# Optimization experiments

Measured on AMD Instinct MI355X. Metric: run time of the kernel, lower is better.

Reference implementation:

```python
"""Hybrid bidirectional encoder trunk: 4 interleaved layers (mixer pattern A, B, C, A).

Each layer:  x += 1/2 * SwiGLU_1(RMSNorm(x))        (macaron half-step FFN)
             x += Mixer_{i mod 3}(RMSNorm(x))
             x += 1/2 * SwiGLU_2(RMSNorm(x))        (macaron half-step FFN)
Mixer A: differential attention (dense, bidirectional, ALiBi, QK-norm, learned lambda, subln).
Mixer B: 2-D neighbourhood attention over the 64-wide token grid (clamped min(8,ROWS) x 16
         window, learned per-head 2-D relative position bias, QK-norm).
Mixer C: sliding-window grouped-query attention (|t-s| <= 128, banded 128-blocks, ALiBi,
         QK-norm, learned per-head sink logit).
Input x: (BATCH, SEQ, D_MODEL) float32.  Output: (BATCH, SEQ, D_MODEL).
"""
import math
import jax, jax.numpy as jnp
from jax import lax
import numpy as np

D_MODEL = 2048
BATCH = 2
SEQ = 8192
DEPTH = 4

N_MIXERS = 3
N_LAYERS_A = (DEPTH + 2) // 3
N_LAYERS_B = (DEPTH + 1) // 3
N_LAYERS_C = DEPTH // 3
HEAD_DIM = 128
D_FF = 5632
RMS_EPS = 1e-6
Q_BLOCK = 128
A_HEADS = D_MODEL // (2 * HEAD_DIM)
A_VDIM = 2 * HEAD_DIM
B_HEADS = D_MODEL // HEAD_DIM
GRID_W = 64
NA_ROWS = 8
NA_COLS = 16
C_HEADS = D_MODEL // HEAD_DIM
C_KV_HEADS = 4
C_GROUP = C_HEADS // C_KV_HEADS
C_WINDOW = 128


def rms_norm(x, g):
    x32 = x.astype(jnp.float32)
    y = x32 * lax.rsqrt(jnp.mean(x32 * x32, axis=-1, keepdims=True) + RMS_EPS)
    return (y * g.astype(jnp.float32)).astype(x.dtype)


def swiglu(x, w_gate, w_up, w_down):
    return (jax.nn.silu(x @ w_gate) * (x @ w_up)) @ w_down


def alibi_slopes(n_heads):
    return jnp.asarray(2.0 ** (-8.0 * np.arange(1, n_heads + 1) / n_heads), dtype=jnp.float32)


def diff_attention(h, w_qkv, q_gain, k_gain, lq1, lk1, lq2, lk2, subln_g, w_o, lambda_init):
    B, S, _ = h.shape
    qk_w = A_HEADS * 2 * HEAD_DIM
    q, k, v = jnp.split(h @ w_qkv, [qk_w, 2 * qk_w], axis=-1)
    q = rms_norm(q.reshape(B, S, A_HEADS, 2, HEAD_DIM), q_gain)
    k = rms_norm(k.reshape(B, S, A_HEADS, 2, HEAD_DIM), k_gain)
    v = v.reshape(B, S, A_HEADS, A_VDIM)
    lam = (jnp.exp(jnp.sum(lq1.astype(jnp.float32) * lk1.astype(jnp.float32)))
           - jnp.exp(jnp.sum(lq2.astype(jnp.float32) * lk2.astype(jnp.float32))) + lambda_init)
    slopes = alibi_slopes(A_HEADS)
    pos = jnp.arange(S)
    n_blk = S // Q_BLOCK
    scale = HEAD_DIM ** -0.5
    q_blocks = q.reshape(B, n_blk, Q_BLOCK, A_HEADS, 2, HEAD_DIM).transpose(1, 0, 2, 3, 4, 5)

    def one_block(args):
        qb, t0 = args
        t = t0 + jnp.arange(Q_BLOCK)
        dist = jnp.abs(t[:, None] - pos[None, :]).astype(jnp.float32)
        s = (jnp.einsum('bqhcd,bkhcd->bhcqk', qb, k).astype(jnp.float32) * scale
             - slopes[:, None, None, None] * dist)
        p = jax.nn.softmax(s, axis=-1)
        a = p[:, :, 0] - lam * p[:, :, 1]
        return jnp.einsum('bhqk,bkhe->bqhe', a.astype(v.dtype), v)

    o = lax.map(one_block, (q_blocks, jnp.arange(n_blk) * Q_BLOCK))
    o = o.transpose(1, 0, 2, 3, 4).reshape(B, S, A_HEADS, A_VDIM)
    o = rms_norm(o, subln_g) * (1.0 - lambda_init)
    return o.reshape(B, S, A_HEADS * A_VDIM) @ w_o


def neighbourhood_attention(h, w_qkv, q_gain, k_gain, rel_bias, w_o):
    B, S, _ = h.shape
    rows = S // GRID_W
    kr = min(NA_ROWS, rows)
    kc = NA_COLS
    q, k, v = jnp.split(h @ w_qkv, 3, axis=-1)
    q = rms_norm(q.reshape(B, rows, GRID_W, B_HEADS, HEAD_DIM), q_gain)
    k = rms_norm(k.reshape(B, rows, GRID_W, B_HEADS, HEAD_DIM), k_gain)
    v = v.reshape(B, rows, GRID_W, B_HEADS, HEAD_DIM)
    cols = np.arange(GRID_W)
    c_start = np.clip(cols - kc // 2, 0, GRID_W - kc)
    col_idx = c_start[:, None] + np.arange(kc)
    dcol = col_idx - cols[:, None] + (NA_COLS - 1)
    bias_cols = rel_bias[:, :, dcol]
    scale = HEAD_DIM ** -0.5

    def one_row(r):
        r_start = jnp.clip(r - kr // 2, 0, rows - kr)
        k_win = lax.dynamic_slice_in_dim(k, r_start, kr, axis=1)[:, :, col_idx]
        v_win = lax.dynamic_slice_in_dim(v, r_start, kr, axis=1)[:, :, col_idx]
        q_r = lax.dynamic_index_in_dim(q, r, axis=1, keepdims=False)
        drow = r_start + jnp.arange(kr) - r + (NA_ROWS - 1)
        bias = jnp.take(bias_cols, drow, axis=1).transpose(0, 2, 1, 3)
        s = (jnp.einsum('bchd,brckhd->bhcrk', q_r, k_win).astype(jnp.float32) * scale
             + bias[None].astype(jnp.float32))
        p = jax.nn.softmax(s.reshape(B, B_HEADS, GRID_W, kr * kc), axis=-1)
        p = p.reshape(B, B_HEADS, GRID_W, kr, kc)
        return jnp.einsum('bhcrk,brckhd->bchd', p.astype(v.dtype), v_win)

    o = lax.map(one_row, jnp.arange(rows))
    o = o.transpose(1, 0, 2, 3, 4).reshape(B, S, B_HEADS * HEAD_DIM)
    return o @ w_o


def window_gqa(h, w_qkv, q_gain, k_gain, sink, w_o):
    B, S, _ = h.shape
    q_w = C_HEADS * HEAD_DIM
    kv_w = C_KV_HEADS * HEAD_DIM
    q, k, v = jnp.split(h @ w_qkv, [q_w, q_w + kv_w], axis=-1)
    n_blk = S // Q_BLOCK
    q = rms_norm(q.reshape(B, n_blk, Q_BLOCK, C_KV_HEADS, C_GROUP, HEAD_DIM), q_gain)
    k = rms_norm(k.reshape(B, S, C_KV_HEADS, HEAD_DIM), k_gain)
    v = v.reshape(B, S, C_KV_HEADS, HEAD_DIM)
    pad = ((0, 0), (Q_BLOCK, Q_BLOCK), (0, 0), (0, 0))
    kp = jnp.pad(k, pad).reshape(B, n_blk + 2, Q_BLOCK, C_KV_HEADS, HEAD_DIM)
    vp = jnp.pad(v, pad).reshape(B, n_blk + 2, Q_BLOCK, C_KV_HEADS, HEAD_DIM)
    k_band = jnp.concatenate([kp[:, :-2], kp[:, 1:-1], kp[:, 2:]], axis=2)
    v_band = jnp.concatenate([vp[:, :-2], vp[:, 1:-1], vp[:, 2:]], axis=2)
    blk0 = jnp.arange(n_blk)[:, None] * Q_BLOCK
    t = blk0 + jnp.arange(Q_BLOCK)
    s_pos = blk0 - Q_BLOCK + jnp.arange(3 * Q_BLOCK)
    dist = jnp.abs(t[:, :, None] - s_pos[:, None, :])
    valid = (dist <= C_WINDOW) & (s_pos[:, None, :] >= 0) & (s_pos[:, None, :] < S)
    slopes = alibi_slopes(C_HEADS).reshape(C_KV_HEADS, C_GROUP)
    scale = HEAD_DIM ** -0.5
    s = (jnp.einsum('bnqkgd,bnskd->bkgnqs', q, k_band).astype(jnp.float32) * scale
         - slopes[:, :, None, None, None] * dist.astype(jnp.float32))
    s = jnp.where(valid, s, -jnp.inf)
    sink_l = jnp.broadcast_to(sink.astype(jnp.float32).reshape(C_KV_HEADS, C_GROUP)[None, :, :, None, None, None],
                              s.shape[:-1] + (1,))
    p = jax.nn.softmax(jnp.concatenate([s, sink_l], axis=-1), axis=-1)[..., :-1]
    o = jnp.einsum('bkgnqs,bnskd->bnqkgd', p.astype(v.dtype), v_band)
    return o.reshape(B, S, C_HEADS * HEAD_DIM) @ w_o


def setup_inputs(seed: int = 0) -> dict:
    key = jax.random.key(seed)
    keys = iter(jax.random.split(key, 40))
    f32 = jnp.float32

    def w(shape, fan_in):
        return jax.random.normal(next(keys), shape, f32) * (fan_in ** -0.5)

    def gain(shape):
        return 1.0 + 0.02 * jax.random.normal(next(keys), shape, f32)

    def small(shape, s):
        return s * jax.random.normal(next(keys), shape, f32)

    return {
        "x": jax.random.normal(next(keys), (BATCH, SEQ, D_MODEL), f32),
        "norm_ffn1": gain((DEPTH, D_MODEL)),
        "ffn1_w_gate": w((DEPTH, D_MODEL, D_FF), D_MODEL),
        "ffn1_w_up": w((DEPTH, D_MODEL, D_FF), D_MODEL),
        "ffn1_w_down": w((DEPTH, D_FF, D_MODEL), D_FF),
        "norm_mix": gain((DEPTH, D_MODEL)),
        "norm_ffn2": gain((DEPTH, D_MODEL)),
        "ffn2_w_gate": w((DEPTH, D_MODEL, D_FF), D_MODEL),
        "ffn2_w_up": w((DEPTH, D_MODEL, D_FF), D_MODEL),
        "ffn2_w_down": w((DEPTH, D_FF, D_MODEL), D_FF),
        "a_w_qkv": w((N_LAYERS_A, D_MODEL, 2 * A_HEADS * 2 * HEAD_DIM + A_HEADS * A_VDIM), D_MODEL),
        "a_q_norm": gain((N_LAYERS_A, HEAD_DIM)),
        "a_k_norm": gain((N_LAYERS_A, HEAD_DIM)),
        "a_lambda_q1": small((N_LAYERS_A, HEAD_DIM), 0.1),
        "a_lambda_k1": small((N_LAYERS_A, HEAD_DIM), 0.1),
        "a_lambda_q2": small((N_LAYERS_A, HEAD_DIM), 0.1),
        "a_lambda_k2": small((N_LAYERS_A, HEAD_DIM), 0.1),
        "a_subln": gain((N_LAYERS_A, A_VDIM)),
        "a_w_o": w((N_LAYERS_A, A_HEADS * A_VDIM, D_MODEL), A_HEADS * A_VDIM),
        "b_w_qkv": w((N_LAYERS_B, D_MODEL, 3 * B_HEADS * HEAD_DIM), D_MODEL),
        "b_q_norm": gain((N_LAYERS_B, HEAD_DIM)),
        "b_k_norm": gain((N_LAYERS_B, HEAD_DIM)),
        "b_rel_bias": small((N_LAYERS_B, B_HEADS, 2 * NA_ROWS - 1, 2 * NA_COLS - 1), 0.5),
        "b_w_o": w((N_LAYERS_B, B_HEADS * HEAD_DIM, D_MODEL), B_HEADS * HEAD_DIM),
        "c_w_qkv": w((N_LAYERS_C, D_MODEL, (C_HEADS + 2 * C_KV_HEADS) * HEAD_DIM), D_MODEL),
        "c_q_norm": gain((N_LAYERS_C, HEAD_DIM)),
        "c_k_norm": gain((N_LAYERS_C, HEAD_DIM)),
        "c_sink": small((N_LAYERS_C, C_HEADS), 1.0),
        "c_w_o": w((N_LAYERS_C, C_HEADS * HEAD_DIM, D_MODEL), C_HEADS * HEAD_DIM),
    }


def reference(x, norm_ffn1, ffn1_w_gate, ffn1_w_up, ffn1_w_down, norm_mix, norm_ffn2,
              ffn2_w_gate, ffn2_w_up, ffn2_w_down,
              a_w_qkv, a_q_norm, a_k_norm, a_lambda_q1, a_lambda_k1, a_lambda_q2, a_lambda_k2,
              a_subln, a_w_o,
              b_w_qkv, b_q_norm, b_k_norm, b_rel_bias, b_w_o,
              c_w_qkv, c_q_norm, c_k_norm, c_sink, c_w_o):
    for i in range(DEPTH):
        x = x + 0.5 * swiglu(rms_norm(x, norm_ffn1[i]), ffn1_w_gate[i], ffn1_w_up[i], ffn1_w_down[i])
        h = rms_norm(x, norm_mix[i])
        kind, j = i % N_MIXERS, i // N_MIXERS
        if kind == 0:
            lambda_init = 0.8 - 0.6 * math.exp(-0.3 * i)
            y = diff_attention(h, a_w_qkv[j], a_q_norm[j], a_k_norm[j], a_lambda_q1[j], a_lambda_k1[j],
                               a_lambda_q2[j], a_lambda_k2[j], a_subln[j], a_w_o[j], lambda_init)
        elif kind == 1:
            y = neighbourhood_attention(h, b_w_qkv[j], b_q_norm[j], b_k_norm[j], b_rel_bias[j], b_w_o[j])
        else:
            y = window_gqa(h, c_w_qkv[j], c_q_norm[j], c_k_norm[j], c_sink[j], c_w_o[j])
        x = x + y
        x = x + 0.5 * swiglu(rms_norm(x, norm_ffn2[i]), ffn2_w_gate[i], ffn2_w_up[i], ffn2_w_down[i])
    return x
```

## Files before the change

### kernel.hip

```cpp
#include <hip/hip_runtime.h>
#include <hip/hip_bf16.h>
#include <cstdio>
#include <cstdint>
#include <cmath>
__device__ __forceinline__ int tid_fresh() { int t = threadIdx.x; asm volatile("" : "+v"(t)); return t; }
namespace pg8 {
#define PG8_LAS __attribute__((address_space(3)))
typedef unsigned short bf16_t;
typedef short bf16x8 __attribute__((ext_vector_type(8)));
typedef float f32x4 __attribute__((ext_vector_type(4)));
typedef unsigned u32x4 __attribute__((ext_vector_type(4)));
constexpr int BM = 256, BK = 64, HALF = 128, HTB = HALF * BK * 2  , STAGE_BYTES = 8 * HTB, NXCD = 8, WGM = 8;

__host__ __device__ __forceinline__ int lds_byte(int r, int c) { const int st = (r >> 4) * 2 + (c >> 5), rr = r & 15, cc = c & 31, ob = rr * 64 + cc * 2; return st * 1024 + (ob ^ (((ob >> 9) & 1) << 5)); }
__host__ __device__ __forceinline__ void stage_rc(int b, int& R, int& C) { const int st = b / 1024, sb = b % 1024, swz = sb ^ (((sb >> 9) & 1) << 5); R = (st >> 1) * 16 + swz / 64; C = (st & 1) * 32 + (swz % 64) / 2; }
__host__ __device__ __forceinline__ int perm32(int rho) { const int n = rho >> 4, i = rho & 15; return 8 * (i >> 2) + 4 * n + (i & 3); }

struct Unit { int pm, pn; };
struct Gemm { const bf16_t* A; const bf16_t* Bt; int M, N, K, lda, ldb; };

struct StaticOrder {
    int nM, nN, nwg, G, c;
    __host__ __device__ void init(int M, int N, int G_, int c_) { nM = M / BM; nN = N / BM; nwg = nM * nN; G = G_; c = c_; }
    __host__ __device__ bool next(int i, Unit& u) const {
// ... 322 lines not shown
#pragma unroll
    for (int r = 0; r < 16; ++r) { const float c = (float)((r & 3) + 8 * (r >> 2)); p[r] = fmaf(ns, fabsf(d0 - c), p[r]); }
  }
};
struct ModC2 {
  float slopeS, sinkS; int qk0; int qw0;
  template <int H> __device__ __forceinline__ bool skip(int jt) const { const int d = qw0 - jt * KVBLK - 32 * H; return d > 128 + 31 || d < -(128 + 31); }
  __device__ __forceinline__ float m_init() const { return sinkS; }
  __device__ __forceinline__ float l_init() const { return 1.f; }
  template <int H> __device__ __forceinline__ void apply(f32x16& p, int jt) const {
    const float d0 = (float)(qk0 - jt * KVBLK - 32 * H), ns = -slopeS;
#pragma unroll
    for (int r = 0; r < 16; ++r) { const float c = (float)((r & 3) + 8 * (r >> 2)); const float e = fabsf(d0 - c); p[r] = e <= 128.f ? fmaf(ns, e, p[r]) : NEG; }
  }
};
struct ModB2 {
  const float* tbl;
  int r, r_start, kr0, tb0, kc0;
  int rs_u, cw0;
  template <int H> __device__ __forceinline__ bool skip(int jt) const { const int kr = kr0 + jt; if ((unsigned)(kr - rs_u) >= 8u) return true;
    const int lo = cw0 - 8 < 0 ? 0 : cw0 - 8, hi_ = (cw0 + 23 > 48 ? 48 : cw0 + 23) + 15; return 32 * H > hi_ || 32 * H + 31 < lo; }
  __device__ __forceinline__ float m_init() const { return -1e5f; }
  __device__ __forceinline__ float l_init() const { return 0.f; }
  template <int H> __device__ __forceinline__ void apply(f32x16& p, int jt) const {
    const int kr = kr0 + jt; const bool rowok = (unsigned)(kr - r_start) < 8u;
    int drow = kr - r + 7; drow = drow < 0 ? 0 : (drow > 14 ? 14 : drow);
    const float* tb = tbl + (tb0 + drow * 31 + 32 * H);
#pragma unroll
    for (int rr = 0; rr < 16; ++rr) { const int c = (rr & 3) + 8 * (rr >> 2);
      const bool ok = rowok && (unsigned)(c + 32 * H + kc0) < 16u; const float b = tb[c];
      p[rr] = ok ? p[rr] + b : NEG; }
  }
};
template <int NCB, int LDQ, int LDK, int LDO, class Mod>
__device__ __forceinline__ void attn_unit_dma(const bf16* __restrict__ Qb, const bf16* __restrict__ Kh, const bf16* __restrict__ Vh, bf16* __restrict__ Ob, int NT, const Mod& mod,
                                              __attribute__((address_space(3))) unsigned char* ldsl) {
  typedef __attribute__((address_space(3))) unsigned LU; typedef DmaGeo<NCB> G;
  const int tid = tid_fresh(), wid = __builtin_amdgcn_readfirstlane(tid >> 6), lane = tid & 63, r32 = lane & 31, hi = lane >> 5;
  char* lds = (char*)ldsl;
  float m_reg = mod.m_init(), l_reg = mod.l_init(); f32x16 o[NCB] = {}; bf16x8 qr[8];
  const bf16* Qw = Qb + (long)(wid * QBLK + r32) * LDQ + hi * 8;
#pragma unroll
  for (int d0 = 0; d0 < 8; ++d0) qr[d0] = *reinterpret_cast<const bf16x8*>(Qw + d0 * 16);
  const int krow = 4 * wid + (lane >> 4);
  const unsigned koff = (unsigned)(krow * LDK + (((lane & 15) ^ (krow & 7)) * 8)) * 2u;
  constexpr int PPK = NCB / 2, KSTEP = 64 / PPK;
  const int kk0 = (wid / PPK) * 8 + ((lane & 31) >> 2), vk0 = (kk0 & ~0xC) | ((kk0 & 4) << 1) | ((kk0 & 8) >> 1);
  const unsigned voff = (unsigned)(vk0 * LDK + ((2 * (wid % PPK) + (lane >> 5)) * 32 + (lane & 3) * 8)) * 2u;
  constexpr size_t TILE_B = (size_t)KVBLK * LDK * 2;
#define DMA_TILE(b, jt) do { const char* kg_ = (const char*)Kh + (size_t)(jt) * TILE_B; const char* vg_ = (const char*)Vh + (size_t)(jt) * TILE_B;                              \
    __builtin_amdgcn_global_load_lds((const unsigned*)(kg_ + koff), (LU*)(ldsl + (b) * G::BUF + wid * 1024), 16, 0, 0);                                                       \
    __builtin_amdgcn_global_load_lds((const unsigned*)(kg_ + koff + 32 * LDK * 2), (LU*)(ldsl + (b) * G::BUF + (wid + 8) * 1024), 16, 0, 0);                                  \
    _Pragma("unroll") for (int i_ = 0; i_ < PPK; ++i_)                                                                                                                        \
      __builtin_amdgcn_global_load_lds((const unsigned*)(vg_ + voff + i_ * KSTEP * LDK * 2), (LU*)(ldsl + (b) * G::BUF + G::KB + (wid + 8 * i_) * 1024), 16, 0, 0); } while (0)
#define TILE_SYNC() do { asm volatile("s_waitcnt vmcnt(0)" ::: "memory"); __syncthreads(); } while (0)
#define RESC(a) do { if (__any((a) < 1.f)) { asm volatile("; rescale (rare): keep this a real branch" ::: "memory"); \
    _Pragma("unroll") for (int d = 0; d < NCB; ++d) _Pragma("unroll") for (int r = 0; r < 16; ++r) o[d][r] *= (a); } } while (0)
  const int vbase = (int)(uintptr_t)(ldsl + G::KB) + v_rd_base(lane);
  DMA_TILE(0, 0); TILE_SYNC();
  for (int j = 0; j < NT; ++j) {
    const int b = j & 1;
    if (j + 1 < NT) DMA_TILE(b ^ 1, j + 1);
    const char* Ks = lds + b * G::BUF; const int vb = vbase + b * G::BUF;
    f32x16 p0, p1; float alpha; bf16x8 paA, paB;
    if (!mod.template skip<0>(j)) { qk_half<0>(p0, Ks, qr, r32, hi); mod.template apply<0>(p0, j); sm_half(p0, m_reg, l_reg, alpha, paA, paB); RESC(alpha); SBAR(); pv_half<NCB, 0>(o, vb, paA, paB); }
    if (!mod.template skip<1>(j)) { qk_half<1>(p1, Ks, qr, r32, hi); mod.template apply<1>(p1, j); sm_half(p1, m_reg, l_reg, alpha, paA, paB); RESC(alpha); SBAR(); pv_half<NCB, 2>(o, vb, paA, paB); }
    TILE_SYNC();
  }
  const float rl = __builtin_amdgcn_rcpf(l_reg);
  unsigned short* Orow = (unsigned short*)Ob + (long)(wid * QBLK + r32) * LDO + hi * 8;
#pragma unroll
  for (int d0 = 0; d0 < NCB; ++d0)
#pragma unroll
    for (int g = 0; g < 4; g += 2) {
      unsigned ax = cvtpk(o[d0][4 * g + 0] * rl, o[d0][4 * g + 1] * rl), ay = cvtpk(o[d0][4 * g + 2] * rl, o[d0][4 * g + 3] * rl);
      unsigned bx = cvtpk(o[d0][4 * g + 4] * rl, o[d0][4 * g + 5] * rl), by = cvtpk(o[d0][4 * g + 6] * rl, o[d0][4 * g + 7] * rl);
      auto rx = __builtin_amdgcn_permlane32_swap(ax, bx, false, false); auto ry = __builtin_amdgcn_permlane32_swap(ay, by, false, false);
      u32x4 w = {rx[0], ry[0], rx[1], ry[1]};
      *reinterpret_cast<u32x4*>(Orow + d0 * 32 + 8 * g) = w; }
#undef DMA_TILE
#undef TILE_SYNC
#undef RESC
}
}
constexpr int NWAVES = 8;
constexpr int BATCH = 2, SEQ = 8192, DM = 2048, DFF = 5632, DEPTH = 4, HD = 128;
constexpr int M = BATCH * SEQ;
constexpr int LD2 = DM + 128, LDF = DFF + 128;
constexpr int LDQA = 6144 + 128, LDQC = 3072 + 128, LDOC = 4096 + 128;
constexpr int NGU = 2 * DFF;
constexpr float RMS_EPS = 1e-6f;
constexpr size_t MiB = 1u << 20;
constexpr size_t WS_CTL = 0, CTL_ZERO_BYTES = 1 * MiB;
constexpr size_t SZ_WGU = (size_t)NGU * LD2 * 2, SZ_WDN = (size_t)DM * LDF * 2, SZ_WQKV = (size_t)6144 * LD2 * 2, SZ_WO = (size_t)DM * LD2 * 2;
constexpr size_t WS_WGU = 2 * MiB;
constexpr size_t WS_WDN = WS_WGU + 8 * SZ_WGU;
constexpr size_t WS_WQKV = WS_WDN + 8 * SZ_WDN;
constexpr size_t WS_WO = WS_WQKV + 4 * SZ_WQKV;
constexpr size_t WS_H = WS_WO + 4 * SZ_WO;
constexpr size_t WS_ACT = WS_H + (size_t)M * LD2 * 2;
constexpr size_t WS_QKV = WS_ACT + (size_t)M * LDF * 2;
constexpr size_t WS_OC = WS_QKV + (size_t)M * LDQA * 2;
constexpr size_t WS_O = WS_OC + (size_t)M * LDOC * 2;
constexpr size_t WS_ROWSS = WS_O + (size_t)M * LD2 * 2;
constexpr size_t WS_END = WS_ROWSS + (size_t)12 * M * 32 * 4;
constexpr int CW_Q = 8192;
constexpr int CW_BAR = 4096;
constexpr int RING_OFF = 0, RING_BYTES = 131072;
constexpr int LDSCTL_OFF = RING_BYTES, MISC_OFF = LDSCTL_OFF + 320;
constexpr int RSTD_OFF = LDSCTL_OFF + 2048;
constexpr int QKN_OFF = LDSCTL_OFF + 4096;
constexpr int LDS_BYTES = 147456;
static_assert(att::A_LDS_BYTES <= RING_BYTES && att::TBL2_OFF + att::TBL_FLOATS * 4 <= RING_BYTES, "attention LDS inside the ring region");

#define GAS __attribute__((address_space(1)))
#define LAS __attribute__((address_space(3)))
typedef unsigned short bf16;
typedef unsigned v4u __attribute__((ext_vector_type(4)));
typedef unsigned v2u __attribute__((ext_vector_type(2)));
typedef float f32x4 __attribute__((ext_vector_type(4)));
typedef short bf16x8 __attribute__((ext_vector_type(8)));
#define LDS_WAIT() asm volatile("s_waitcnt lgkmcnt(0)" ::: "memory")
#define VM_WAIT() asm volatile("s_waitcnt vmcnt(0)" ::: "memory")
__device__ __forceinline__ unsigned pk2(float lo, float hi) { return pg8::cvt_pk_bf16(lo, hi); }
__device__ __forceinline__ float bflo(unsigned w) { return __uint_as_float(w << 16); }
__device__ __forceinline__ float bfhi(unsigned w) { return __uint_as_float(w & 0xffff0000u); }

#define XB_TMO      128
#define XB_XCNT(j)  (256  + 64 * (j))
#define XB_XSUB(j)  (1280 + 64 * (j))
#define XB_XGEN(j)  (2304 + 64 * (j))
#define XB_TOP      3328
#define XB_TOPGEN   3392
#define XCD_BAR_WORDS 3456
#define XB_SPIN_CAP (1u << 23)

__device__ __forceinline__ unsigned xb_ld(unsigned* p)              { return __hip_atomic_load(p, __ATOMIC_RELAXED, __HIP_MEMORY_SCOPE_AGENT); }
__device__ __forceinline__ unsigned xb_add(unsigned* p, unsigned v) { return __hip_atomic_fetch_add(p, v, __ATOMIC_RELAXED, __HIP_MEMORY_SCOPE_AGENT); }
__device__ __forceinline__ unsigned xb_xcc_id() { return (unsigned)__builtin_amdgcn_s_getreg((3 << 11) | 20) & 0xFu; }
#define XB_SPIN(cond, bar) do { unsigned _sp = 0; while (cond) { __builtin_amdgcn_s_sleep(1); \
    if ((++_sp & 255u) == 0u) { if (xb_ld(&(bar)[XB_TMO])) break; if (_sp > XB_SPIN_CAP) { atomicAdd(&(bar)[XB_TMO], 1u); break; } } } } while (0)

struct XcdBarrier {
    unsigned* bar; unsigned x;
    volatile LAS unsigned* st;
};

__device__ __forceinline__ XcdBarrier xcd_barrier_post(unsigned* bar, volatile LAS unsigned* st) {
    XcdBarrier b; b.bar = bar; b.x = xb_xcc_id(); b.st = st;
    if (threadIdx.x == 0) (void)xb_add(&bar[XB_XCNT(b.x)], 1u);
    return b;
}
__device__ __forceinline__ void xcd_barrier_complete(unsigned* bar, unsigned x, unsigned& nloc, unsigned& nx) {
    const unsigned G = gridDim.x * gridDim.y * gridDim.z;
    unsigned sum, cnt, mine, sp = 0u;
    for (;;) {
        sum = 0u; cnt = 0u; mine = 0u;
#pragma unroll
        for (unsigned j = 0; j < 16; ++j) { const unsigned c = xb_ld(&bar[XB_XCNT(j)]); sum += c; cnt += (c > 0u) ? 1u : 0u; mine = (j == x) ? c : mine; }
        if (sum == G) break;
        __builtin_amdgcn_s_sleep(1);
        if ((++sp & 255u) == 0u) { if (xb_ld(&bar[XB_TMO])) break; if (sp > XB_SPIN_CAP) { atomicAdd(&bar[XB_TMO], 1u); break; } }
    }
    nloc = mine > 0u ? mine : 1u; nx = cnt > 0u ? cnt : 1u;
}

__device__ __forceinline__ void xcd_barrier(const XcdBarrier& b) {
    asm volatile("s_waitcnt vmcnt(0)" ::: "memory");
    __syncthreads();
    if (threadIdx.x == 0) {
        unsigned* bar = b.bar;
        __builtin_amdgcn_s_waitcnt(0);
        unsigned nloc = b.st[0], nx = b.st[1];
        if (nloc == 0u) { xcd_barrier_complete(bar, b.x, nloc, nx); b.st[0] = nloc; b.st[1] = nx; }
        const unsigned old = xb_add(&bar[XB_XSUB(b.x)], 1u);
        const unsigned gen = old / nloc;
        if (old + 1u == (gen + 1u) * nloc) {
            __builtin_amdgcn_fence(__ATOMIC_RELEASE, "agent");
            asm volatile("s_waitcnt vmcnt(0)" ::: "memory");
            const unsigned og = xb_add(&bar[XB_TOP], 1u);
            const unsigned tg = og / nx;
            if (og + 1u == (tg + 1u) * nx) xb_add(&bar[XB_TOPGEN], 1u);
            else XB_SPIN(xb_ld(&bar[XB_TOPGEN]) == tg, bar);
            __builtin_amdgcn_fence(__ATOMIC_ACQUIRE, "agent");
            xb_add(&bar[XB_XGEN(b.x)], 1u);
            asm volatile("s_waitcnt vmcnt(0)" ::: "memory");
        } else {
            XB_SPIN(xb_ld(&bar[XB_XGEN(b.x)]) == gen, bar);
            __builtin_amdgcn_fence(__ATOMIC_ACQUIRE, "agent");
            asm volatile("s_waitcnt vmcnt(0)" ::: "memory");
        }
    }
    __syncthreads();
}

constexpr int PTR_OFF = LDSCTL_OFF + 1024;
constexpr int I_OUT = 29, I_WS = 30, N_PTRS = 31;
__device__ __forceinline__ unsigned long long tbl_u64(LAS unsigned char* lds, int i) {
    const unsigned long long v = ((volatile LAS unsigned long long*)(lds + PTR_OFF))[i];
    const unsigned lo = __builtin_amdgcn_readfirstlane((unsigned)v), hi = __builtin_amdgcn_readfirstlane((unsigned)(v >> 32));
    return ((unsigned long long)hi << 32) | lo;
}
__device__ __forceinline__ const float* tbl_in(LAS unsigned char* lds, int i) { return (const float*)(const GAS float*)tbl_u64(lds, i); }
__device__ __forceinline__ unsigned char* tbl_ws(LAS unsigned char* lds) { return (unsigned char*)(GAS unsigned char*)tbl_u64(lds, I_WS); }
struct Geo { int tid, lane, wave, vcu, G, gw, NGW; };
__device__ __forceinline__ Geo geo() { Geo g; g.tid = tid_fresh(); g.lane = g.tid & 63; g.wave = __builtin_amdgcn_readfirstlane(g.tid >> 6);
    g.G = gridDim.x; { const int bx = blockIdx.x; g.vcu = (g.G % 8 == 0) ? (bx % 8) * (g.G / 8) + bx / 8 : bx; } g.gw = g.vcu * NWAVES + g.wave; g.NGW = g.G * NWAVES; return g; }
__device__ __forceinline__ float wave_sum(float v) {
#pragma unroll
    for (int o = 1; o < 64; o <<= 1) v += __shfl_xor(v, o);
    return v;
}
__device__ __forceinline__ void p0_transpose_item(const float* W, const float* g, int K, int N, bf16* WT, int k0, int n0, int drow0, LAS float* scr, int lane) {
    const int ldw = K + 128;
    const int c = lane & 7;
    f32x4 ga = (f32x4){1.f, 1.f, 1.f, 1.f}, gb = ga;
    if (g) { ga = *(const GAS f32x4*)(g + k0 + 8 * c); gb = *(const GAS f32x4*)(g + k0 + 8 * c + 4); }
    float wv[32];
#pragma unroll
    for (int i = 0; i < 32; ++i) wv[i] = __builtin_nontemporal_load(&W[(size_t)(k0 + 2 * i + (lane >> 5)) * N + n0 + (lane & 31)]);
#pragma unroll
    for (int i = 0; i < 32; ++i) scr[(2 * i + (lane >> 5)) * 33 + (lane & 31)] = wv[i];
    LDS_WAIT(); asm volatile("" ::: "memory");
#pragma unroll
    for (int j = 0; j < 4; ++j) { const int n = (lane >> 3) + 8 * j; const LAS float* s = scr + (8 * c) * 33 + n;
        v4u o; o.x = pk2(s[0 * 33] * ga.x, s[1 * 33] * ga.y); o.y = pk2(s[2 * 33] * ga.z, s[3 * 33] * ga.w); o.z = pk2(s[4 * 33] * gb.x, s[5 * 33] * gb.y); o.w = pk2(s[6 * 33] * gb.z, s[7 * 33] * gb.w);
        *(GAS v4u*)(WT + (size_t)(drow0 + n) * ldw + k0 + 8 * c) = o; }
    LDS_WAIT(); asm volatile("" ::: "memory");
}
__device__ __forceinline__ void p0_plain(const float* W, const float* g, int K, int N, bf16* WT, int item, LAS float* scr, int lane) {
    const int nblk = N / 32, kb = item / nblk, nb = item % nblk;
    p0_transpose_item(W, g, K, N, WT, 64 * kb, 32 * nb, 32 * nb, scr, lane);
}
__device__ __forceinline__ void p0_gu(const float* W, const float* g, bf16* WT, int up, int item, LAS float* scr, int lane) {
    const int nblk = DFF / 32, kb = item / nblk, nb = item % nblk, n0 = 32 * nb;
    p0_transpose_item(W, g, DM, DFF, WT, 64 * kb, n0, (n0 >> 7) * 256 + up * 128 + (n0 & 127), scr, lane);
}

__device__ __forceinline__ void xcast_phase(const float* x, bf16* xb, float* rowss) {
    const Geo F = geo(); const int gw = F.gw, NGW = F.NGW;
    for (int m = gw; m < M; m += NGW) {
        const GAS f32x4* xr = (const GAS f32x4*)(x + (size_t)m * DM) + F.lane;
        f32x4 v[8]; float s = 0.f;
#pragma unroll
        for (int j = 0; j < 8; ++j) v[j] = xr[64 * j];
        GAS v2u* o8 = (GAS v2u*)(xb + (size_t)m * LD2) + F.lane;
#pragma unroll
        for (int j = 0; j < 8; ++j) { v2u w; w.x = pk2(v[j].x, v[j].y); w.y = pk2(v[j].z, v[j].w); o8[64 * j] = w;
            const float r0 = bflo(w.x), r1 = bfhi(w.x), r2 = bflo(w.y), r3 = bfhi(w.y); s += (r0 * r0 + r1 * r1) + (r2 * r2 + r3 * r3); }
        s = wave_sum(s);
        if (F.lane < 32) rowss[(size_t)m * 32 + F.lane] = F.lane == 0 ? s : 0.f;
    }
}
__device__ __forceinline__ void combineA_phase(const bf16* OC, bf16* O, float lam, float post, const float* sg) {
    const Geo F = geo(); const int gw = F.gw, NGW = F.NGW;
    const int half = F.lane >> 5, li = F.lane & 31;
    const f32x4 s0 = *((const GAS f32x4*)sg + 2 * li), s1 = *((const GAS f32x4*)sg + 2 * li + 1);
    for (int t = gw; t < M * 4; t += NGW) {
        const int task = t * 2 + half, row = task >> 3, h = task & 7;
        const v4u a = *(const GAS v4u*)(OC + (size_t)row * LDOC + (h * 2 + 0) * 256 + li * 8);
        const v4u b = *(const GAS v4u*)(OC + (size_t)row * LDOC + (h * 2 + 1) * 256 + li * 8);
        float d[8] = {bflo(a.x) - lam * bflo(b.x), bfhi(a.x) - lam * bfhi(b.x), bflo(a.y) - lam * bflo(b.y), bfhi(a.y) - lam * bfhi(b.y),
                      bflo(a.z) - lam * bflo(b.z), bfhi(a.z) - lam * bfhi(b.z), bflo(a.w) - lam * bflo(b.w), bfhi(a.w) - lam * bfhi(b.w)};
        float s = 0.f;
#pragma unroll
        for (int i = 0; i < 8; ++i) s += d[i] * d[i];
        s += __shfl_xor(s, 1); s += __shfl_xor(s, 2); s += __shfl_xor(s, 4); s += __shfl_xor(s, 8); s += __shfl_xor(s, 16);
        const float rs = post / sqrtf(s * (1.f / 256.f) + RMS_EPS);
        v4u o; o.x = pk2(d[0] * rs * s0.x, d[1] * rs * s0.y); o.y = pk2(d[2] * rs * s0.z, d[3] * rs * s0.w);
        o.z = pk2(d[4] * rs * s1.x, d[5] * rs * s1.y); o.w = pk2(d[6] * rs * s1.z, d[7] * rs * s1.w);
        *(GAS v4u*)(O + (size_t)row * LD2 + h * 256 + li * 8) = o;
    }
}

__device__ __forceinline__ int clampi(int v, int lo, int hi) { return v < lo ? lo : (v > hi ? hi : v); }
__device__ __forceinline__ void attnA_phase(const bf16* QKV, bf16* OC, const float* gq, const float* gk, unsigned* qctr, LAS unsigned char* ldsl) {
    const Geo F = geo();
    volatile LAS unsigned* slot = (volatile LAS unsigned*)(ldsl + MISC_OFF) + 16;
    float gmq = fmaxf(fabsf(gq[F.lane]), fabsf(gq[F.lane + 64])), gmk = fmaxf(fabsf(gk[F.lane]), fabsf(gk[F.lane + 64]));
#pragma unroll
    for (int o = 1; o < 64; o <<= 1) { gmq = fmaxf(gmq, __shfl_xor(gmq, o)); gmk = fmaxf(gmk, __shfl_xor(gmk, o)); }
    const float twoB = 2.f * gmq * gmk * att::ISCALE;
    const int qi = blockIdx.x & 7;
    unsigned* ctr = qctr + 64 * qi;
    for (;;) {
        if (F.tid == 0) slot[0] = __hip_atomic_fetch_add(ctr, 1u, __ATOMIC_RELAXED, __HIP_MEMORY_SCOPE_AGENT);
        __syncthreads();
        const unsigned p = (unsigned)__builtin_amdgcn_readfirstlane((int)slot[0]);
        __syncthreads();
        if (p >= 128u) break;
        const int r = p >> 5, i = p & 31, qblk = (i & 1) ? 15 - (i >> 1) : 16 + (i >> 1);
        int h, bc;
        if (r == 0) { h = 7 - (qi & 1); bc = qi >> 1; } else if (r == 1) { h = qi < 4 ? 5 : 4; bc = qi & 3; } else if (r == 2) { h = qi < 4 ? 0 : 3; bc = qi & 3; } else { h = qi < 4 ? 1 : 2; bc = qi & 3; }
        const int b = bc >> 1, c = bc & 1;
        const float slope = exp2f(-(float)(h + 1));
        const float need = twoB + 30.f + logf(2.f / (expf(slope) - 1.f));
        const float d0f = need / slope + 1.f; const int d0 = d0f > (float)SEQ ? SEQ : (int)d0f;
        const int q0 = qblk * 256;
        int klo = q0 - d0; klo = klo < 0 ? 0 : (klo & ~63);
        int khi = q0 + 256 + d0; khi = khi > SEQ ? SEQ : ((khi + 63) & ~63);
        const int NT = (khi - klo) >> 6;
        const size_t row0 = (size_t)b * SEQ;
        const bf16* Qb = QKV + (row0 + q0) * LDQA + (h * 2 + c) * 128;
        const bf16* Kh = QKV + (row0 + klo) * LDQA + 2048 + (h * 2 + c) * 128;
        const bf16* Vh = QKV + (row0 + klo) * LDQA + 4096 + h * 256;
        bf16* Ob = OC + (row0 + q0) * LDOC + (h * 2 + c) * 256;
        att::ModA2 mod; mod.slopeS = slope * att::ISCALE; mod.qk0 = q0 - klo + (F.tid >> 6) * 32 + (F.lane & 31) - 4 * (F.lane >> 5);
        att::attn_unit_dma<8, LDQA, LDQA, LDOC, att::ModA2>((const att::bf16*)Qb, (const att::bf16*)Kh, (const att::bf16*)Vh, (att::bf16*)Ob, NT, mod, ldsl + RING_OFF);
    }
}
__device__ __forceinline__ void attnB_phase(const bf16* QKV, bf16* O, const float* rel_bias, LAS unsigned char* ldsl) {
    const Geo F = geo(); const int wid = F.tid >> 6, r32 = F.lane & 31, hi = F.lane >> 5;
    float* tbl = (float*)((char*)(ldsl + RING_OFF) + att::TBL2_OFF);
    for (int uidx = F.vcu; uidx < 1024; uidx += F.G) {
        const int qblk = uidx & 31, combo = uidx >> 5, h = combo & 15, b = combo >> 4;
        const int r0 = qblk * 4, lo = clampi(r0 - 4, 0, 120), hi_ = clampi(r0 - 1, 0, 120) + 8; const int NT = hi_ - lo;
        const size_t row0 = (size_t)b * SEQ;
        const bf16* Qb = QKV + (row0 + qblk * 256) * LDQA + h * 128;
        const bf16* Kh = QKV + (row0 + lo * 64) * LDQA + 2048 + h * 128;
        const bf16* Vh = QKV + (row0 + lo * 64) * LDQA + 4096 + h * 128;
        bf16* Ob = O + (row0 + qblk * 256) * LD2 + h * 128;
        for (int i = F.tid; i < att::TBL_FLOATS; i += NWAVES * 64) { const int j = i - 64; tbl[i] = (j >= 0 && j < 465) ? rel_bias[h * 465 + j] * att::ISCALE : 0.f; }
        const int pos = qblk * 256 + wid * 32 + r32, r = pos >> 6, c = pos & 63;
        att::ModB2 mod; mod.tbl = tbl; mod.r = r; mod.r_start = clampi(r - 4, 0, 120); mod.kr0 = lo; mod.tb0 = 64 + 4 * hi - c + 15; mod.kc0 = 4 * hi - clampi(c - 8, 0, 48);
        { const int pw = qblk * 256 + wid * 32; mod.rs_u = __builtin_amdgcn_readfirstlane(clampi((pw >> 6) - 4, 0, 120)); mod.cw0 = __builtin_amdgcn_readfirstlane(pw & 63); }
        att::attn_unit_dma<4, LDQA, LDQA, LD2, att::ModB2>((const att::bf16*)Qb, (const att::bf16*)Kh, (const att::bf16*)Vh, (att::bf16*)Ob, NT, mod, ldsl + RING_OFF);
    }
}
__device__ __forceinline__ void attnC_phase(const bf16* QKV, bf16* O, const float* sink, LAS unsigned char* ldsl) {
    const Geo F = geo(); const int wid = F.tid >> 6, r32 = F.lane & 31, hi = F.lane >> 5;
    for (int uidx = F.vcu; uidx < 1024; uidx += F.G) {
        const int qblk = uidx & 31, combo = uidx >> 5, h = combo & 15, b = combo >> 4, kv = h >> 2;
        const int q0 = qblk * 256, klo = q0 - 128 < 0 ? 0 : q0 - 128, khi = q0 + 384 > SEQ ? SEQ : q0 + 384, NT = (khi - klo) / 64;
        const size_t row0 = (size_t)b * SEQ;
        const bf16* Qb = QKV + (row0 + q0) * LDQC + h * 128;
        const bf16* Kh = QKV + (row0 + klo) * LDQC + 2048 + kv * 128;
        const bf16* Vh = QKV + (row0 + klo) * LDQC + 2560 + kv * 128;
        bf16* Ob = O + (row0 + q0) * LD2 + h * 128;
        att::ModC2 mod; mod.slopeS = exp2f(-0.5f * (float)(h + 1)) * att::ISCALE; mod.sinkS = sink[h] * att::ISCALE; mod.qk0 = q0 + wid * 32 + r32 - klo - 4 * hi; mod.qw0 = __builtin_amdgcn_readfirstlane(q0 + wid * 32 - klo);
        att::attn_unit_dma<4, LDQC, LDQC, LD2, att::ModC2>((const att::bf16*)Qb, (const att::bf16*)Kh, (const att::bf16*)Vh, (att::bf16*)Ob, NT, mod, ldsl + RING_OFF);
    }
}

__device__ __forceinline__ void ph_prologue(LAS unsigned char* lds) {
    const Geo F = geo();
    unsigned char* ws = tbl_ws(lds);
    bf16* const WGU = (bf16*)(ws + WS_WGU); bf16* const WDN = (bf16*)(ws + WS_WDN); bf16* const WQKV = (bf16*)(ws + WS_WQKV); bf16* const WO = (bf16*)(ws + WS_WO);
    LAS float* scr = (LAS float*)(lds + RING_OFF + F.wave * 16384);
    constexpr int IF = (DM / 64) * (DFF / 32);
    static_assert(IF == (DFF / 64) * (DM / 32), "item counts");
    for (int Li = 0; Li < DEPTH; ++Li) {
        const int L = DEPTH - 1 - Li;
        const int kind = L % 3, j = L / 3, nq = kind == 2 ? 3072 : 6144;
        const float* wqkv = kind == 0 ? tbl_in(lds, 10) + (size_t)j * DM * 6144 : tbl_in(lds, kind == 1 ? 19 : 24);
        const float* wo = kind == 0 ? tbl_in(lds, 18) + (size_t)j * DM * DM : tbl_in(lds, kind == 1 ? 23 : 28);
        const int IQ = (DM / 64) * (nq / 32), IO = (DM / 64) * (DM / 32), NIT = 6 * IF + IQ + IO;
        const size_t offF = (size_t)L * DM * DFF;
        bf16* gu1 = WGU + (size_t)(2 * L) * NGU * LD2; bf16* gu2 = gu1 + (size_t)NGU * LD2;
        bf16* dn1 = WDN + (size_t)(2 * L) * DM * LDF; bf16* dn2 = dn1 + (size_t)DM * LDF;
        for (int it = F.gw; it < NIT; it += F.NGW) {
            int r = NIT - 1 - it;
            if (r < IF) { p0_gu(tbl_in(lds, 2) + offF, tbl_in(lds, 1) + L * DM, gu1, 0, r, scr, F.lane); continue; } r -= IF;
            if (r < IF) { p0_gu(tbl_in(lds, 3) + offF, tbl_in(lds, 1) + L * DM, gu1, 1, r, scr, F.lane); continue; } r -= IF;
            if (r < IF) { p0_plain(tbl_in(lds, 4) + offF, nullptr, DFF, DM, dn1, r, scr, F.lane); continue; } r -= IF;
            if (r < IF) { p0_gu(tbl_in(lds, 7) + offF, tbl_in(lds, 6) + L * DM, gu2, 0, r, scr, F.lane); continue; } r -= IF;
            if (r < IF) { p0_gu(tbl_in(lds, 8) + offF, tbl_in(lds, 6) + L * DM, gu2, 1, r, scr, F.lane); continue; } r -= IF;
            if (r < IF) { p0_plain(tbl_in(lds, 9) + offF, nullptr, DFF, DM, dn2, r, scr, F.lane); continue; } r -= IF;
            if (r < IQ) { p0_plain(wqkv, tbl_in(lds, 5) + L * DM, DM, nq, WQKV + (size_t)L * 6144 * LD2, r, scr, F.lane); continue; } r -= IQ;
            p0_plain(wo, nullptr, DM, DM, WO + (size_t)L * DM * LD2, r, scr, F.lane);
        }
    }
    xcast_phase(tbl_in(lds, 0), (bf16*)(ws + WS_H), (float*)(ws + WS_ROWSS));
}
__device__ __forceinline__ int ver_ffn(int s) { return s + ((s + 1) >> 1); }
__device__ __forceinline__ float* rowss_of(unsigned char* ws, int v) { return (float*)(ws + WS_ROWSS) + (size_t)v * M * 32; }
__device__ __forceinline__ void ph_gemm_gu(LAS unsigned char* lds, int s) {
    unsigned char* ws = tbl_ws(lds); const int G = gridDim.x;
    pg8::Gemm g{(const bf16*)(ws + WS_H), (const bf16*)(ws + WS_WGU) + (size_t)s * NGU * LD2, M, NGU, DM, LD2, LD2}; pg8::StaticOrder S; S.init(M, NGU, G, (int)blockIdx.x);
    volatile LAS int* tag = (volatile LAS int*)(lds + MISC_OFF) + 20; if (threadIdx.x == 0) *tag = -1;
    pg8::EpiSwiGLU E{(bf16*)(ws + WS_ACT), LDF, pg8::RstdPanel{rowss_of(ws, ver_ffn(s)), (LAS float*)(lds + RSTD_OFF), tag}};
    pg8::gemm_phase<pg8::EpiSwiGLU, pg8::StaticOrder, true, true>(lds + RING_OFF, g, S, E);
}
__device__ __forceinline__ void ph_gemm_down(LAS unsigned char* lds, int s) {
    unsigned char* ws = tbl_ws(lds); const int G = gridDim.x;
    pg8::Gemm g{(const bf16*)(ws + WS_ACT), (const bf16*)(ws + WS_WDN) + (size_t)s * DM * LDF, M, DM, DFF, LDF, LDF}; pg8::StaticOrder S; S.init(M, DM, G, (int)blockIdx.x);
    const bool last = s == 2 * DEPTH - 1;
    pg8::EpiResid E{s == 0 ? tbl_in(lds, 0) : nullptr, (const bf16*)(ws + WS_H), last ? nullptr : (bf16*)(ws + WS_H), last ? (float*)tbl_in(lds, I_OUT) : nullptr, last ? nullptr : rowss_of(ws, ver_ffn(s) + 1), LD2, DM, 0.5f};
    pg8::gemm_phase<pg8::EpiResid, pg8::StaticOrder, true, true>(lds + RING_OFF, g, S, E);
}
__device__ __forceinline__ void ph_gemm_qkv(LAS unsigned char* lds, int L) {
    unsigned char* ws = tbl_ws(lds); const int G = gridDim.x; const int nq = (L % 3) == 2 ? 3072 : 6144;
// ... 96 lines not shown
```

Baseline: 11.63 ms.

## Adaptively bound ALiBi key range in diff-attention using running log-sum-exp

The differential-attention phase first processes a small core band of key tiles around each query block. It then computes the block-wide minimum log-sum-exp and derives a tighter ALiBi cutoff distance from it, processing only the left and right tiles still within that bound. The goal is to skip far-away key tiles whose weights are negligible, replacing the fixed worst-case bound based on gain magnitudes. This adds a block-level reduction and barriers mid-unit, and the accuracy depends on the margin constant. Separately, the weight transpose loop now writes loads straight to LDS with partial unroll, cutting register pressure.

```diff
diff --git a/kernel.hip b/kernel.hip
--- a/kernel.hip
+++ b/kernel.hip
@@ -428,6 +428,85 @@
 #undef TILE_SYNC
 #undef RESC
 }
+template <int LDQ, int LDK, int LDO, class Mod>
+__device__ __forceinline__ void attn_unit_dma_A(const bf16* __restrict__ Qb, const bf16* __restrict__ Kh, const bf16* __restrict__ Vh, bf16* __restrict__ Ob, int q0, int seq_tiles, float slope, float needC, const Mod& mod,
+                                              __attribute__((address_space(3))) unsigned char* ldsl, volatile __attribute__((address_space(3))) float* red) {
+  constexpr int NCB = 8;
+  typedef __attribute__((address_space(3))) unsigned LU; typedef DmaGeo<NCB> G;
+  const int tid = tid_fresh(), wid = __builtin_amdgcn_readfirstlane(tid >> 6), lane = tid & 63, r32 = lane & 31, hi = lane >> 5;
+  char* lds = (char*)ldsl;
+  float m_reg = mod.m_init(), l_reg = mod.l_init(); f32x16 o[NCB] = {}; bf16x8 qr[8];
+  const bf16* Qw = Qb + (long)(wid * QBLK + r32) * LDQ + hi * 8;
+#pragma unroll
+  for (int d0 = 0; d0 < 8; ++d0) qr[d0] = *reinterpret_cast<const bf16x8*>(Qw + d0 * 16);
+  const int krow = 4 * wid + (lane >> 4);
+  const unsigned koff = (unsigned)(krow * LDK + (((lane & 15) ^ (krow & 7)) * 8)) * 2u;
+  constexpr int PPK = NCB / 2, KSTEP = 64 / PPK;
+  const int kk0 = (wid / PPK) * 8 + ((lane & 31) >> 2), vk0 = (kk0 & ~0xC) | ((kk0 & 4) << 1) | ((kk0 & 8) >> 1);
+  const unsigned voff = (unsigned)(vk0 * LDK + ((2 * (wid % PPK) + (lane >> 5)) * 32 + (lane & 3) * 8)) * 2u;
+  constexpr size_t TILE_B = (size_t)KVBLK * LDK * 2;
+#define DMA_TILE(b, jt) do { const char* kg_ = (const char*)Kh + (size_t)(jt) * TILE_B; const char* vg_ = (const char*)Vh + (size_t)(jt) * TILE_B;                              \
+    __builtin_amdgcn_global_load_lds((const unsigned*)(kg_ + koff), (LU*)(ldsl + (b) * G::BUF + wid * 1024), 16, 0, 0);                                                       \
+    __builtin_amdgcn_global_load_lds((const unsigned*)(kg_ + koff + 32 * LDK * 2), (LU*)(ldsl + (b) * G::BUF + (wid + 8) * 1024), 16, 0, 0);                                  \
+    _Pragma("unroll") for (int i_ = 0; i_ < PPK; ++i_)                                                                                                                        \
+      __builtin_amdgcn_global_load_lds((const unsigned*)(vg_ + voff + i_ * KSTEP * LDK * 2), (LU*)(ldsl + (b) * G::BUF + G::KB + (wid + 8 * i_) * 1024), 16, 0, 0); } while (0)
+#define TILE_SYNC() do { asm volatile("s_waitcnt vmcnt(0)" ::: "memory"); __syncthreads(); } while (0)
+#define RESC(a) do { if (__any((a) < 1.f)) { asm volatile("; rescale (rare): keep this a real branch" ::: "memory"); \
+    _Pragma("unroll") for (int d = 0; d < NCB; ++d) _Pragma("unroll") for (int r = 0; r < 16; ++r) o[d][r] *= (a); } } while (0)
+  const int vbase = (int)(uintptr_t)(ldsl + G::KB) + v_rd_base(lane);
+  const int tq = q0 >> 6;
+  int c0 = tq - 1; c0 = c0 < 0 ? 0 : c0; int c1 = tq + 5; c1 = c1 > seq_tiles ? seq_tiles : c1;
+  int L0 = 0, nL = 0, n = c1 - c0;
+#define JT_(j) (seg == 0 ? c0 + (j) : ((j) < nL ? L0 + (j) : c1 + (j) - nL))
+  for (int seg = 0; seg < 2; ++seg) {
+    if (n > 0) {
+      DMA_TILE(0, JT_(0)); TILE_SYNC();
+      for (int j = 0; j < n; ++j) {
+        const int b = j & 1;
+        if (j + 1 < n) DMA_TILE(b ^ 1, JT_(j + 1));
+        const int jt = JT_(j);
+        const char* Ks = lds + b * G::BUF; const int vb = vbase + b * G::BUF;
+        f32x16 p0, p1; float alpha; bf16x8 paA, paB;
+        { qk_half<0>(p0, Ks, qr, r32, hi); mod.template apply<0>(p0, jt); sm_half(p0, m_reg, l_reg, alpha, paA, paB); RESC(alpha); SBAR(); pv_half<NCB, 0>(o, vb, paA, paB); }
+        { qk_half<1>(p1, Ks, qr, r32, hi); mod.template apply<1>(p1, jt); sm_half(p1, m_reg, l_reg, alpha, paA, paB); RESC(alpha); SBAR(); pv_half<NCB, 2>(o, vb, paA, paB); }
+        TILE_SYNC();
+      }
+    }
+    if (seg == 0) {
+      float lse = fmaf(m_reg, SCALE, __logf(l_reg));
+#pragma unroll
+      for (int o_ = 1; o_ < 64; o_ <<= 1) lse = fminf(lse, __shfl_xor(lse, o_));
+      if (lane == 0) red[wid] = lse;
+      __syncthreads();
+      float lmin = red[0];
+#pragma unroll
+      for (int w_ = 1; w_ < 8; ++w_) lmin = fminf(lmin, red[w_]);
+      __syncthreads();
+      float d0f = (needC - lmin) / slope + 1.f; d0f = d0f < 0.f ? 0.f : d0f; const float smax = (float)(seq_tiles * 64);
+      const int d0 = __builtin_amdgcn_readfirstlane(d0f > smax ? seq_tiles * 64 : (int)d0f);
+      int klo = q0 - d0; klo = klo < 0 ? 0 : (klo >> 6);
+      int khi = q0 + 256 + d0; khi = khi > seq_tiles * 64 ? seq_tiles : ((khi + 63) >> 6);
+      L0 = klo; nL = c0 - klo; nL = nL < 0 ? 0 : nL;
+      int nR = khi - c1; nR = nR < 0 ? 0 : nR;
+      n = nL + nR;
+    }
+  }
+#undef JT_
+  const float rl = __builtin_amdgcn_rcpf(l_reg);
+  unsigned short* Orow = (unsigned short*)Ob + (long)(wid * QBLK + r32) * LDO + hi * 8;
+#pragma unroll
+  for (int d0 = 0; d0 < NCB; ++d0)
+#pragma unroll
+    for (int g = 0; g < 4; g += 2) {
+      unsigned ax = cvtpk(o[d0][4 * g + 0] * rl, o[d0][4 * g + 1] * rl), ay = cvtpk(o[d0][4 * g + 2] * rl, o[d0][4 * g + 3] * rl);
+      unsigned bx = cvtpk(o[d0][4 * g + 4] * rl, o[d0][4 * g + 5] * rl), by = cvtpk(o[d0][4 * g + 6] * rl, o[d0][4 * g + 7] * rl);
+      auto rx = __builtin_amdgcn_permlane32_swap(ax, bx, false, false); auto ry = __builtin_amdgcn_permlane32_swap(ay, by, false, false);
+      u32x4 w = {rx[0], ry[0], rx[1], ry[1]};
+      *reinterpret_cast<u32x4*>(Orow + d0 * 32 + 8 * g) = w; }
+#undef DMA_TILE
+#undef TILE_SYNC
+#undef RESC
+}
 }
 constexpr int NWAVES = 8;
 constexpr int BATCH = 2, SEQ = 8192, DM = 2048, DFF = 5632, DEPTH = 4, HD = 128;
@@ -562,11 +641,8 @@
     const int c = lane & 7;
     f32x4 ga = (f32x4){1.f, 1.f, 1.f, 1.f}, gb = ga;
     if (g) { ga = *(const GAS f32x4*)(g + k0 + 8 * c); gb = *(const GAS f32x4*)(g + k0 + 8 * c + 4); }
-    float wv[32];
-#pragma unroll
-    for (int i = 0; i < 32; ++i) wv[i] = __builtin_nontemporal_load(&W[(size_t)(k0 + 2 * i + (lane >> 5)) * N + n0 + (lane & 31)]);
-#pragma unroll
-    for (int i = 0; i < 32; ++i) scr[(2 * i + (lane >> 5)) * 33 + (lane & 31)] = wv[i];
+#pragma unroll 8
+    for (int i = 0; i < 32; ++i) { const int kk = 2 * i + (lane >> 5); scr[kk * 33 + (lane & 31)] = __builtin_nontemporal_load(&W[(size_t)(k0 + kk) * N + n0 + (lane & 31)]); }
     LDS_WAIT(); asm volatile("" ::: "memory");
 #pragma unroll
     for (int j = 0; j < 4; ++j) { const int n = (lane >> 3) + 8 * j; const LAS float* s = scr + (8 * c) * 33 + n;
@@ -640,19 +716,16 @@
         if (r == 0) { h = 7 - (qi & 1); bc = qi >> 1; } else if (r == 1) { h = qi < 4 ? 5 : 4; bc = qi & 3; } else if (r == 2) { h = qi < 4 ? 0 : 3; bc = qi & 3; } else { h = qi < 4 ? 1 : 2; bc = qi & 3; }
         const int b = bc >> 1, c = bc & 1;
         const float slope = exp2f(-(float)(h + 1));
-        const float need = twoB + 30.f + logf(2.f / (expf(slope) - 1.f));
-        const float d0f = need / slope + 1.f; const int d0 = d0f > (float)SEQ ? SEQ : (int)d0f;
+        const float needC = 0.5f * twoB + 30.f + logf(2.f / (expf(slope) - 1.f));
         const int q0 = qblk * 256;
-        int klo = q0 - d0; klo = klo < 0 ? 0 : (klo & ~63);
-        int khi = q0 + 256 + d0; khi = khi > SEQ ? SEQ : ((khi + 63) & ~63);
-        const int NT = (khi - klo) >> 6;
         const size_t row0 = (size_t)b * SEQ;
         const bf16* Qb = QKV + (row0 + q0) * LDQA + (h * 2 + c) * 128;
-        const bf16* Kh = QKV + (row0 + klo) * LDQA + 2048 + (h * 2 + c) * 128;
-        const bf16* Vh = QKV + (row0 + klo) * LDQA + 4096 + h * 256;
+        const bf16* Kh = QKV + row0 * LDQA + 2048 + (h * 2 + c) * 128;
+        const bf16* Vh = QKV + row0 * LDQA + 4096 + h * 256;
         bf16* Ob = OC + (row0 + q0) * LDOC + (h * 2 + c) * 256;
-        att::ModA2 mod; mod.slopeS = slope * att::ISCALE; mod.qk0 = q0 - klo + (F.tid >> 6) * 32 + (F.lane & 31) - 4 * (F.lane >> 5);
-        att::attn_unit_dma<8, LDQA, LDQA, LDOC, att::ModA2>((const att::bf16*)Qb, (const att::bf16*)Kh, (const att::bf16*)Vh, (att::bf16*)Ob, NT, mod, ldsl + RING_OFF);
+        att::ModA2 mod; mod.slopeS = slope * att::ISCALE; mod.qk0 = q0 + (F.tid >> 6) * 32 + (F.lane & 31) - 4 * (F.lane >> 5);
+        att::attn_unit_dma_A<LDQA, LDQA, LDOC, att::ModA2>((const att::bf16*)Qb, (const att::bf16*)Kh, (const att::bf16*)Vh, (att::bf16*)Ob, q0, SEQ / 64, slope, needC, mod, ldsl + RING_OFF,
+                                                          (volatile LAS float*)(ldsl + MISC_OFF) + 24);
     }
 }
 __device__ __forceinline__ void attnB_phase(const bf16* QKV, bf16* O, const float* rel_bias, LAS unsigned char* ldsl) {
```

Result: no change. 11.44 ms (-1.6%).
